# Optimization experiments

Measured on AMD Instinct MI355X. Metric: run time of the kernel, lower is better.

The kernel has to match this reference:

```python
import jax, jax.numpy as jnp
from jax import lax
import numpy as np


D_MODEL = 1024
BATCH = 8
SEQ = 4096
DEPTH = 4

GRID_W = 64
CTX_LEN = 256
MIXER_KINDS = ('rwkv7', 'rglru', 'natten')
RMS_EPS = 1e-6

RW_HEAD_DIM = 64
RW_HEADS = D_MODEL // RW_HEAD_DIM
RW_LORA = 64
RW_GN_EPS = 64e-5

LRU_WIDTH = 1408
LRU_BLOCKS = 16
LRU_BLOCK_DIM = LRU_WIDTH // LRU_BLOCKS
LRU_CONV = 4
LRU_C = 8.0

NA_HEAD_DIM = 64
NA_HEADS = D_MODEL // NA_HEAD_DIM
NA_WIDTH = NA_HEADS * NA_HEAD_DIM
WIN_H = 8
WIN_W = 16
ROPE_THETA = 10000.0


def rms_norm(x, g, eps=RMS_EPS):
    xf = x.astype(jnp.float32)
    xf = xf * lax.rsqrt(jnp.mean(xf * xf, axis=-1, keepdims=True) + eps)
    return xf.astype(x.dtype) * g


def centred_shift(h):
    prev = jnp.pad(h[:, :-1], ((0, 0), (1, 0), (0, 0)))
    nxt = jnp.pad(h[:, 1:], ((0, 0), (0, 1), (0, 0)))
    return 0.5 * (prev + nxt)


def rwkv7_project(h, p):
    B, T, D = h.shape
    heads = lambda t: t.reshape(B, T, RW_HEADS, RW_HEAD_DIM)
    xx = centred_shift(h) - h
    mu = p['mu']
    xr, xw, xk, xv, xa, xg = [h + xx * mu[j] for j in range(6)]
    w_in = p['w_in']
    r = heads(xr @ w_in[0])
    k = heads(xk @ w_in[1])
    v = heads(xv @ w_in[2])
    gate = jax.nn.silu(xg @ w_in[3])
    k_k = p['k_ka'][0].reshape(RW_HEADS, RW_HEAD_DIM)
    k_a = p['k_ka'][1].reshape(RW_HEADS, RW_HEAD_DIM)
    kkf = (k * k_k).astype(jnp.float32)
    kk = (kkf / jnp.maximum(jnp.sqrt(jnp.sum(kkf * kkf, -1, keepdims=True)), 1e-12)).astype(k.dtype)
    b0, down, up = p['lora_b0'], p['lora_down'], p['lora_up']
    decay, a, k_dir = [], [], []
    for d in range(2):
        w_log = -jax.nn.softplus(-(b0[d, 0] + jnp.tanh(xw @ down[d, 0]) @ up[d, 0])) - 0.5
        a_d = heads(jax.nn.sigmoid(b0[d, 1] + (xa @ down[d, 1]) @ up[d, 1]))
        decay.append(heads(jnp.exp(-jnp.exp(w_log))))
        a.append(a_d)
        k_dir.append(k * (1.0 + (a_d - 1.0) * k_a))
    return dict(r=r, v=v, kk=kk, decay=decay, a=a, k=k_dir, gate=gate)


def rwkv7_scan(proj, d, s0, reverse):
    def step(S, inp):
        r_t, w_t, k_t, kk_t, a_t, v_t = inp
        sa = jnp.einsum('bhvk,bhk->bhv', S, -kk_t)
        S = (S * w_t[:, :, None, :] + sa[..., None] * (kk_t * a_t)[:, :, None, :]
             + v_t[..., None] * k_t[:, :, None, :])
        return S, jnp.einsum('bhvk,bhk->bhv', S, r_t)
    xs = tuple(jnp.moveaxis(t, 1, 0) for t in
               (proj['r'], proj['decay'][d], proj['k'][d], proj['kk'], proj['a'][d], proj['v']))
    s_final, ys = lax.scan(step, s0, xs, reverse=reverse)
    return jnp.moveaxis(ys, 0, 1), s_final


def rwkv7_output(proj, y, p):
    B, T, H, Dh = y.shape
    yf = y.astype(jnp.float32)
    mean = jnp.mean(yf, -1, keepdims=True)
    var = jnp.mean(jnp.square(yf - mean), -1, keepdims=True)
    yn = ((yf - mean) * lax.rsqrt(var + RW_GN_EPS)).astype(y.dtype).reshape(B, T, H * Dh)
    yn = yn * p['gn'][0] + p['gn'][1]
    r, v, r_k = proj['r'], proj['v'], p['r_k']
    bonus = (jnp.sum(r * proj['k'][0] * r_k, -1, keepdims=True)
             + jnp.sum(r * proj['k'][1] * r_k, -1, keepdims=True)) * v
    return ((yn + bonus.reshape(B, T, H * Dh)) * proj['gate']) @ p['w_out']


def rwkv7_mixer(h_l, h_c, p, ctx_out):
    proj_c = rwkv7_project(h_c, p)
    proj_l = rwkv7_project(h_l, p)
    s0 = jnp.zeros((h_l.shape[0], RW_HEADS, RW_HEAD_DIM, RW_HEAD_DIM), h_l.dtype)
    ys_c, ys_l = [], []
    for d in range(2):
        rev = d == 1
        y_c, s_c = rwkv7_scan(proj_c, d, s0, rev)
        y_l, _ = rwkv7_scan(proj_l, d, s_c, rev)
        ys_c.append(y_c)
        ys_l.append(y_l)
    out_l = rwkv7_output(proj_l, ys_l[0] + ys_l[1], p)
    out_c = rwkv7_output(proj_c, ys_c[0] + ys_c[1], p) if ctx_out else None
    return out_l, out_c


def depthwise_conv_centred(x, w, b):
    T = x.shape[1]
    xp = jnp.pad(x, ((0, 0), (LRU_CONV // 2, LRU_CONV - 1 - LRU_CONV // 2), (0, 0)))
    out = b + xp[:, 0:T] * w[0]
    for j in range(1, LRU_CONV):
        out = out + xp[:, j:j + T] * w[j]
    return out


def block_diag(x, w, b):
    B, T, _ = x.shape
    xb = x.reshape(B, T, LRU_BLOCKS, LRU_BLOCK_DIM)
    return jnp.einsum('btnc,ncd->btnd', xb, w).reshape(B, T, LRU_WIDTH) + b


def rglru_coeffs(x, p, d):
    r = jax.nn.sigmoid(block_diag(x, p['gate_w'][d, 0], p['gate_b'][d, 0]))
    i = jax.nn.sigmoid(block_diag(x, p['gate_w'][d, 1], p['gate_b'][d, 1]))
    log_a = -LRU_C * r * jax.nn.softplus(-p['lam'][d])
    a = jnp.exp(log_a)
    b = jnp.sqrt(-jnp.expm1(2.0 * log_a)) * (i * x)
    return a, b


def linear_scan(a, b, h0, reverse):
    def combine(e1, e2):
        a1, b1 = e1
        a2, b2 = e2
        return a1 * a2, a2 * b1 + b2
    a_cum, b_cum = lax.associative_scan(combine, (a, b), axis=1, reverse=reverse)
    h = a_cum * h0[:, None, :] + b_cum
    final = h[:, 0] if reverse else h[:, -1]
    return h, final


def rglru_mixer(h_l, h_c, p, ctx_out):
    def pre(h):
        z = h @ p['w_in']
        xr, g = z[..., :LRU_WIDTH], z[..., LRU_WIDTH:]
        return depthwise_conv_centred(xr, p['conv_w'], p['conv_b']), jax.nn.silu(g)
    x_c, g_c = pre(h_c)
    x_l, g_l = pre(h_l)
    h0 = jnp.zeros((h_l.shape[0], LRU_WIDTH), h_l.dtype)
    hs_c, hs_l = [], []
    for d in range(2):
        rev = d == 1
        a, b = rglru_coeffs(x_c, p, d)
        hc, hc_final = linear_scan(a, b, h0, rev)
        a, b = rglru_coeffs(x_l, p, d)
        hl, _ = linear_scan(a, b, hc_final, rev)
        hs_c.append(hc)
        hs_l.append(hl)
    out_l = ((hs_l[0] + hs_l[1]) * g_l) @ p['w_out']
    out_c = ((hs_c[0] + hs_c[1]) * g_c) @ p['w_out'] if ctx_out else None
    return out_l, out_c


def axial_rope(x, row, col):
    half = x.shape[-1] // 2
    nfreq = half // 2
    inv = ROPE_THETA ** (-jnp.arange(nfreq, dtype=jnp.float32) / nfreq)
    def rot(xp, pos):
        ang = pos.astype(jnp.float32)[:, None] * inv
        cos = jnp.cos(ang)[None, :, None, :]
        sin = jnp.sin(ang)[None, :, None, :]
        x1, x2 = xp[..., :nfreq], xp[..., nfreq:]
        return jnp.concatenate([x1 * cos - x2 * sin, x1 * sin + x2 * cos], -1).astype(x.dtype)
    return jnp.concatenate([rot(x[..., :half], row), rot(x[..., half:], col)], -1)


def natten_mixer(h_l, h_c, p, ctx_out):
    B, T, _ = h_l.shape
    rows = T // GRID_W
    kh = min(WIN_H, rows)
    H, Dh = NA_HEADS, NA_HEAD_DIM
    scale = Dh ** -0.5

    def project(h):
        n = h.shape[1]
        q, k, v, g = jnp.split(h @ p['w_in'], 4, axis=-1)
        q = rms_norm(q.reshape(B, n, H, Dh), p['qk_g'][0])
        k = rms_norm(k.reshape(B, n, H, Dh), p['qk_g'][1])
        return q, k, v.reshape(B, n, H, Dh), jax.nn.silu(g)

    q_c, k_c, v_c, g_c = project(h_c)
    q_l, k_l, v_l, g_l = project(h_l)
    pos = jnp.arange(T)
    row, col = pos // GRID_W, pos % GRID_W
    q_rot = axial_rope(q_l, row, col)
    k_rot = axial_rope(k_l, row, col)
    to_rows = lambda t: jnp.moveaxis(t.reshape(B, rows, GRID_W, H, Dh), 1, 0)
    k_grid = k_rot.reshape(B, rows, GRID_W, H, Dh)
    v_grid = v_l.reshape(B, rows, GRID_W, H, Dh)

    cols = np.arange(GRID_W)
    c_start = np.clip(cols - WIN_W // 2, 0, GRID_W - WIN_W)
    col_ok = (cols[None, :] >= c_start[:, None]) & (cols[None, :] < c_start[:, None] + WIN_W)
    col_ok = jnp.asarray(col_ok)[:, None, :]
    dc_idx = np.clip(cols[None, :] - cols[:, None] + WIN_W - 1, 0, 2 * WIN_W - 2)
    n_band = kh * GRID_W

    def row_block(args):
        r, q_r, q_p = args
        start = jnp.clip(r - kh // 2, 0, rows - kh)
        k_band = lax.dynamic_slice_in_dim(k_grid, start, kh, axis=1)
        v_band = lax.dynamic_slice_in_dim(v_grid, start, kh, axis=1)
        s_band = jnp.einsum('bqhd,bikhd->bhqik', q_r, k_band).astype(jnp.float32) * scale
        dr_idx = start + jnp.arange(kh) - r + WIN_H - 1
        bias = p['rpb'][:, dr_idx[None, :, None], dc_idx[:, None, :]]
        s_band = jnp.where(col_ok, s_band + bias.astype(jnp.float32), -jnp.inf)
        s_band = s_band.reshape(B, H, GRID_W, n_band)
        s_ctx = jnp.einsum('bqhd,bchd->bhqc', q_p, k_c).astype(jnp.float32) * scale
        prob = jax.nn.softmax(jnp.concatenate([s_band, s_ctx], -1), axis=-1).astype(v_l.dtype)
        o = jnp.einsum('bhqj,bjhd->bqhd', prob[..., :n_band], v_band.reshape(B, n_band, H, Dh))
        return o + jnp.einsum('bhqc,bchd->bqhd', prob[..., n_band:], v_c)

    o = lax.map(row_block, (jnp.arange(rows), to_rows(q_rot), to_rows(q_l)))
    o = jnp.moveaxis(o, 0, 1).reshape(B, T, NA_WIDTH)
    out_l = (o * g_l) @ p['w_out']
    out_c = None
    if ctx_out:
        s = jnp.einsum('bqhd,bkhd->bhqk', q_c, k_c).astype(jnp.float32) * scale
        prob = jax.nn.softmax(s, axis=-1).astype(v_c.dtype)
        o_c = jnp.einsum('bhqk,bkhd->bqhd', prob, v_c).reshape(B, h_c.shape[1], NA_WIDTH)
        out_c = (o_c * g_c) @ p['w_out']
    return out_l, out_c


MIXERS = {'rwkv7': rwkv7_mixer, 'rglru': rglru_mixer, 'natten': natten_mixer}


def layer_forward(x, ctx, c_act, cctx_act, p, kind, ctx_out):
    mod_l = c_act @ p['ada_w'] + p['ada_b']
    mod_c = cctx_act @ p['ada_w'] + p['ada_b']
    shift_l, scale_l, gate_l = jnp.split(mod_l[:, None, :], 3, axis=-1)
    shift_c, scale_c, gate_c = jnp.split(mod_c, 3, axis=-1)
    h_l = rms_norm(x, p['norm_g']) * (1.0 + scale_l) + shift_l
    h_c = rms_norm(ctx, p['norm_g']) * (1.0 + scale_c) + shift_c
    y_l, y_c = MIXERS[kind](h_l, h_c, p, ctx_out)
    x = x + gate_l * y_l
    if ctx_out:
        ctx = ctx + gate_c * y_c
    return x, ctx


def _normal(key, shape, scale):
    return scale * jax.random.normal(key, shape, jnp.float32)


def _ada_params(ks, pre):
    return {
        pre + 'norm_g': 1.0 + _normal(ks[0], (D_MODEL,), 0.02),
# ... rest of the reference not shown
```

## Files before the change

kernel.hip:

```cpp
#include <hip/hip_runtime.h>
#include <hip/hip_cooperative_groups.h>
#include <cstdio>
#include <cstdint>
namespace cg = cooperative_groups;

#ifndef N_LAUNCH_MODE
#define N_LAUNCH_MODE 1
#endif

typedef unsigned short bf16_t;
typedef short bf16x8 __attribute__((ext_vector_type(8)));
typedef float f32x4 __attribute__((ext_vector_type(4)));
typedef float f32x16 __attribute__((ext_vector_type(16)));
typedef float f32x2 __attribute__((ext_vector_type(2)));
typedef unsigned u32x4 __attribute__((ext_vector_type(4)));
typedef unsigned u32x2 __attribute__((ext_vector_type(2)));

#define DEVI __device__ __forceinline__

constexpr int D = 1024, NB = 8, SEQ = 4096, CTX = 256;
constexpr int ML = NB * SEQ;
constexpr int MC = NB * CTX;
constexpr int MT = ML + MC;
constexpr int LW = 1408;
constexpr int NTHR = 512;
constexpr int NPHASE = 21;
constexpr int LDS_BYTES = 163840;
__device__ constexpr int REP[21] = {1,1,1,1,1,1,1,1,1,1,1,1,1,1,1,1,1,1,1,1,1};

constexpr size_t SZ_ACT = (size_t)MT * 1024 * 2;
constexpr size_t OFF_MOD = 0;
constexpr size_t OFF_W0IN = 524288;
constexpr size_t SZ_RWIN = (size_t)4352 * 1024 * 2;
constexpr size_t SZ_RWUP = (size_t)4 * 1024 * 64 * 2;
constexpr size_t SZ_SQ = (size_t)1024 * 1024 * 2;
constexpr size_t OFF_W0UP = OFF_W0IN + SZ_RWIN;
constexpr size_t OFF_W0OUT = OFF_W0UP + SZ_RWUP;
constexpr size_t OFF_W3IN = OFF_W0OUT + SZ_SQ;
constexpr size_t OFF_W3UP = OFF_W3IN + SZ_RWIN;
constexpr size_t OFF_W3OUT = OFF_W3UP + SZ_RWUP;
constexpr size_t OFF_W1IN = OFF_W3OUT + SZ_SQ;
constexpr size_t OFF_W1G = OFF_W1IN + (size_t)2816 * 1024 * 2;
constexpr size_t OFF_W1OUT = OFF_W1G + (size_t)16 * 4 * 96 * 96 * 2;
constexpr size_t OFF_W2IN = OFF_W1OUT + (size_t)1024 * 1408 * 2;
constexpr size_t OFF_W2OUT = OFF_W2IN + (size_t)4096 * 1024 * 2;
constexpr size_t OFF_XC = OFF_W2OUT + SZ_SQ;
constexpr size_t OFF_BON = OFF_XC + (size_t)MC * 1024 * 4;
constexpr size_t OFF_BIG = OFF_BON + (size_t)2 * MT * 16 * 4;
constexpr size_t OFF_HB = OFF_BIG;
constexpr size_t OFF_A0 = OFF_BIG + SZ_ACT;
constexpr size_t OFF_A1 = OFF_A0 + SZ_ACT;
constexpr size_t OFF_A2 = OFF_A1 + SZ_ACT;
constexpr size_t OFF_A3 = OFF_A2 + SZ_ACT;
constexpr size_t OFF_A4 = OFF_A3 + SZ_ACT;
constexpr size_t OFF_WD = OFF_A4 + SZ_ACT;
constexpr size_t OFF_AD = OFF_WD + (size_t)MT * 128 * 2;
constexpr size_t WS_END = OFF_AD + (size_t)MT * 128 * 2;
constexpr size_t SZ_LRU = (size_t)MT * LW * 2;
constexpr size_t OFF_HS0 = OFF_BIG;
constexpr size_t OFF_XR = OFF_BIG + SZ_LRU;
constexpr size_t OFF_GG = OFF_XR + SZ_LRU;
constexpr size_t OFF_HS1 = OFF_GG + SZ_LRU;
static_assert(OFF_HS1 + SZ_LRU <= WS_END, "lru overlay");
static_assert(WS_END <= (size_t)536870912, "ws");

struct Params {
  const float* in[45];
  float* out;
  char* ws;
  int ph_lo, ph_hi;
};

DEVI u32x4 mk4(unsigned a, unsigned b, unsigned c, unsigned d) { u32x4 r = {a, b, c, d}; return r; }
DEVI float bf_lo(unsigned u) { return __uint_as_float(u << 16); }
DEVI float bf_hi(unsigned u) { return __uint_as_float(u & 0xffff0000u); }
DEVI float bf2f(bf16_t h) { return __uint_as_float(((unsigned)h) << 16); }
DEVI unsigned pk_bf16(float lo, float hi) { unsigned r; asm("v_cvt_pk_bf16_f32 %0, %1, %2" : "=v"(r) : "v"(lo), "v"(hi)); return r; }
DEVI bf16_t f2bf(float f) { return (bf16_t)(pk_bf16(f, 0.f) & 0xffffu); }
DEVI float wave_sum(float v) {
#pragma unroll
  for (int o = 32; o; o >>= 1) v += __shfl_xor(v, o);
  return v;
}
DEVI float sigmoidf_(float x) { return __builtin_amdgcn_rcpf(1.f + __expf(-x)); }
DEVI float siluf_(float x) { return x * __builtin_amdgcn_rcpf(1.f + __expf(-x)); }
DEVI float softplusf_(float x) { return fmaxf(x, 0.f) + __logf(1.f + __expf(-fabsf(x))); }
DEVI f32x16 mfma32(u32x4 a, u32x4 b, f32x16 c) {
  return __builtin_amdgcn_mfma_f32_32x32x16_bf16(__builtin_bit_cast(bf16x8, a), __builtin_bit_cast(bf16x8, b), c, 0, 0, 0);
}
DEVI f32x4 mfma16(u32x4 a, u32x4 b, f32x4 c) {
  return __builtin_amdgcn_mfma_f32_16x16x32_bf16(__builtin_bit_cast(bf16x8, a), __builtin_bit_cast(bf16x8, b), c, 0, 0, 0);
}
template <int CTRL> DEVI float dpp_f(float v) {
  return __int_as_float(__builtin_amdgcn_update_dpp(0, __float_as_int(v), CTRL, 0xf, 0xf, true));
}
DEVI float sum8(float v) {
  v += dpp_f<0xB1>(v);
  v += dpp_f<0x4E>(v);
  v += dpp_f<0x141>(v);
  return v;
}

struct TJob { const float* src; int K, N; bf16_t* dst; int ldd; };

DEVI TJob get_tjob(const Params& p, int j) {
  TJob t;
  if (j < 26) {
    const int l = j / 13, jj = j % 13;
    const int ib = l ? 33 : 4;
    bf16_t* win = (bf16_t*)(p.ws + (l ? OFF_W3IN : OFF_W0IN));
    bf16_t* wup = (bf16_t*)(p.ws + (l ? OFF_W3UP : OFF_W0UP));
    bf16_t* wout = (bf16_t*)(p.ws + (l ? OFF_W3OUT : OFF_W0OUT));
    if (jj < 4) { t.src = p.in[ib + 3] + (size_t)jj * 1048576; t.K = 1024; t.N = 1024; t.dst = win + (size_t)jj * 1048576; t.ldd = 1024; }
    else if (jj < 8) { const int idx = jj - 4, d = idx >> 1, kind = idx & 1;
      t.src = p.in[ib + 6] + (size_t)idx * 65536; t.K = 1024; t.N = 64; t.dst = win + (size_t)(4096 + kind * 128 + d * 64) * 1024; t.ldd = 1024; }
    else if (jj < 12) { const int idx = jj - 8;
      t.src = p.in[ib + 7] + (size_t)idx * 65536; t.K = 64; t.N = 1024; t.dst = wup + (size_t)idx * 65536; t.ldd = 64; }
    else { t.src = p.in[ib + 11]; t.K = 1024; t.N = 1024; t.dst = wout; t.ldd = 1024; }
  } else if (j == 26) { t.src = p.in[19]; t.K = 1024; t.N = 2816; t.dst = (bf16_t*)(p.ws + OFF_W1IN); t.ldd = 1024; }
  else if (j == 27) { t.src = p.in[25]; t.K = 1408; t.N = 1024; t.dst = (bf16_t*)(p.ws + OFF_W1OUT); t.ldd = 1408; }
  else if (j == 28) { t.src = p.in[29]; t.K = 1024; t.N = 4096; t.dst = (bf16_t*)(p.ws + OFF_W2IN); t.ldd = 1024; }
  else { t.src = p.in[32]; t.K = 1024; t.N = 1024; t.dst = (bf16_t*)(p.ws + OFF_W2OUT); t.ldd = 1024; }
  return t;
}

__device__ __forceinline__ void phase0(const Params& p, char* lds) {
  const int tid = threadIdx.x;
  {
    bf16_t* wg = (bf16_t*)(p.ws + OFF_W1G);
    const float* gw = p.in[22];
    const int total = 16 * 4 * 96 * 96;
    for (int e = blockIdx.x * NTHR + tid; e < total; e += gridDim.x * NTHR) {
      const int k = e % 96, n = (e / 96) % 96, dg = (e / 9216) & 3, blk = e / 36864;
      float v = 0.f;
      if (k < 88 && n < 88) v = gw[((size_t)(dg * 16 + blk) * 88 + k) * 88 + n];
      wg[e] = f2bf(v);
    }
  }
  constexpr int N_MOD_ITEMS = 96;
  constexpr int N_TILES = 5152;
  float* act = (float*)lds;
  float* red = (float*)(lds + 36864);
  float* tl = (float*)lds;
  for (int item = blockIdx.x; item < N_MOD_ITEMS + N_TILES; item += gridDim.x) {
    __syncthreads();
    if (item < N_MOD_ITEMS) {
      const int L = item / 24, nc = item % 24;
      const int ib = (L == 0) ? 4 : (L == 1) ? 16 : (L == 2) ? 26 : 33;
      const float* ada_w = p.in[ib + 1];
      const float* ada_b = p.in[ib + 2];
      for (int e = tid; e < 9 * 1024; e += NTHR) {
        const int i = e >> 10, k = e & 1023;
        const float c = (i < 8) ? p.in[1][i * 1024 + k] : p.in[3][k];
        act[e] = siluf_(c);
      }
      __syncthreads();
      const int kq = tid >> 7, nl = tid & 127, n = nc * 128 + nl;
      float acc[9];
#pragma unroll
      for (int i = 0; i < 9; ++i) acc[i] = 0.f;
      for (int k = kq * 256; k < kq * 256 + 256; ++k) {
        const float w = ada_w[(size_t)k * 3072 + n];
#pragma unroll
        for (int i = 0; i < 9; ++i) acc[i] += act[i * 1024 + k] * w;
      }
#pragma unroll
      for (int i = 0; i < 9; ++i) red[(kq * 9 + i) * 128 + nl] = acc[i];
      __syncthreads();
      float* mod = (float*)(p.ws + OFF_MOD) + (size_t)L * 9 * 3072;
      for (int e = tid; e < 9 * 128; e += NTHR) {
        const int i = e >> 7, c = e & 127;
        const float s = red[(0 * 9 + i) * 128 + c] + red[(1 * 9 + i) * 128 + c] + red[(2 * 9 + i) * 128 + c] + red[(3 * 9 + i) * 128 + c];
        mod[i * 3072 + nc * 128 + c] = s + ada_b[nc * 128 + c];
      }
    } else {
      int t = item - N_MOD_ITEMS;
      int j = 0;
      TJob job = get_tjob(p, 0);
      for (;;) {
        const int nt = (job.K >> 6) * (job.N >> 6);
        if (t < nt) break;
        t -= nt; ++j; job = get_tjob(p, j);
      }
      const int ntn = job.N >> 6;
      const int k0 = (t / ntn) * 64, n0 = (t % ntn) * 64;
// ... 121 lines not shown
  const int nslots = gridDim.x >> 3, xcd = bid & 7, slot = bid >> 3;
  const int gm = 4 * ntiles;
  for (int chunk = xcd; chunk * nslots < total; chunk += 8) {
    const int tile = chunk * nslots + slot;
    if (tile >= total) break;
    const int grp = tile / gm, rem = tile - grp * gm;
    const int mt = grp * 4 + (rem & 3), nt = rem >> 2;
    const int m0 = mt * 256, n0 = n_base + nt * 128;
    __syncthreads();
    al.stage(sMu, n0);
    f32x16 acc[2][2];
#pragma unroll
    for (int a = 0; a < 2; ++a)
#pragma unroll
      for (int b = 0; b < 2; ++b)
#pragma unroll
        for (int r = 0; r < 16; ++r) acc[a][b][r] = 0.f;
    typename AL::Regs ar[4];
    u32x4 br[2];
#pragma unroll
    for (int i = 0; i < 4; ++i) al.issue(ar[i], m0 + ldrow + 64 * i, ldk);
#pragma unroll
    for (int i = 0; i < 2; ++i) br[i] = *(const u32x4*)(Bt + (size_t)(n0 + ldrow + 64 * i) * K + ldk);
    __syncthreads();
#pragma unroll
    for (int i = 0; i < 4; ++i) *(u32x4*)(sA + (ldrow + 64 * i) * 72 + ldk) = al.finish(ar[i], sMu, ldk);
#pragma unroll
    for (int i = 0; i < 2; ++i) *(u32x4*)(sB + (ldrow + 64 * i) * 72 + ldk) = br[i];
    __syncthreads();
    for (int kt = 0; kt < nk; ++kt) {
      const int cur = kt & 1;
      const bool more = (kt + 1) < nk;
      const int k0n = (kt + 1) * 64 + ldk;
      if (more) {
#pragma unroll
        for (int i = 0; i < 4; ++i) al.issue(ar[i], m0 + ldrow + 64 * i, k0n);
#pragma unroll
        for (int i = 0; i < 2; ++i) br[i] = *(const u32x4*)(Bt + (size_t)(n0 + ldrow + 64 * i) * K + k0n);
      }
      __builtin_amdgcn_sched_barrier(0);
      const bf16_t* a_ = sA + cur * (256 * 72);
      const bf16_t* b_ = sB + cur * (128 * 72);
#pragma unroll
      for (int kk = 0; kk < 4; ++kk) {
        u32x4 af[2], bfr[2];
#pragma unroll
        for (int mi = 0; mi < 2; ++mi) af[mi] = *(const u32x4*)(a_ + (wm * 64 + mi * 32 + l31) * 72 + kk * 16 + lh * 8);
#pragma unroll
        for (int ni = 0; ni < 2; ++ni) bfr[ni] = *(const u32x4*)(b_ + (wn * 64 + ni * 32 + l31) * 72 + kk * 16 + lh * 8);
#pragma unroll
        for (int mi = 0; mi < 2; ++mi)
#pragma unroll
          for (int ni = 0; ni < 2; ++ni) acc[mi][ni] = mfma32(bfr[ni], af[mi], acc[mi][ni]);
      }
      __builtin_amdgcn_sched_barrier(0);
      if (more) {
        bf16_t* an = sA + (cur ^ 1) * (256 * 72);
        bf16_t* bn = sB + (cur ^ 1) * (128 * 72);
#pragma unroll
        for (int i = 0; i < 4; ++i) *(u32x4*)(an + (ldrow + 64 * i) * 72 + ldk) = al.finish(ar[i], sMu, k0n);
#pragma unroll
        for (int i = 0; i < 2; ++i) *(u32x4*)(bn + (ldrow + 64 * i) * 72 + ldk) = br[i];
      }
      __syncthreads();
    }
#pragma unroll
    for (int mi = 0; mi < 2; ++mi)
#pragma unroll
      for (int ni = 0; ni < 2; ++ni)
#pragma unroll
        for (int q = 0; q < 4; ++q) {
          const int row = m0 + wm * 64 + mi * 32 + l31;
          const int col = n0 + wn * 64 + ni * 32 + 8 * q + 4 * lh;
          f32x4 v = {acc[mi][ni][4 * q], acc[mi][ni][4 * q + 1], acc[mi][ni][4 * q + 2], acc[mi][ni][4 * q + 3]};
          ep(row, col, v);
        }
  }
}


template <class AL, class EP>
__device__ __forceinline__ void gemm256_phase(char* lds, const bf16_t* __restrict__ Bt, int K, int mtiles, int ntiles, const AL al, const EP ep) {
  bf16_t* sA = (bf16_t*)lds;
  bf16_t* sB = (bf16_t*)(lds + 40960);
  float* sMu = (float*)(lds + 81920);
  const int tid = threadIdx.x, lane = tid & 63, wv = tid >> 6, wm = wv >> 1, wn = wv & 1;
  const int l31 = lane & 31, lh = lane >> 5;
  const int nk = K >> 5;
  const int ldrow = tid >> 2, ldk = (tid & 3) * 8;
  const int total = mtiles * ntiles;
  const int nslots = gridDim.x >> 3, xcd = blockIdx.x & 7, slot = blockIdx.x >> 3;
  const int gm = 4 * ntiles;
  for (int chunk = xcd; chunk * nslots < total; chunk += 8) {
    const int tile = chunk * nslots + slot;
    if (tile >= total) break;
    const int grp = tile / gm, rem = tile - grp * gm;
    const int mt = grp * 4 + (rem & 3), nt = rem >> 2;
    const int m0 = mt * 256, n0 = nt * 256;
    __syncthreads();
    al.stage(sMu, n0);
    f32x16 acc[2][4];
#pragma unroll
    for (int a = 0; a < 2; ++a)
#pragma unroll
      for (int b = 0; b < 4; ++b)
#pragma unroll
        for (int r = 0; r < 16; ++r) acc[a][b][r] = 0.f;
    typename AL::Regs ar[2];
    u32x4 br[2];
#pragma unroll
    for (int i = 0; i < 2; ++i) al.issue(ar[i], m0 + ldrow + 128 * i, ldk);
#pragma unroll
    for (int i = 0; i < 2; ++i) br[i] = *(const u32x4*)(Bt + (size_t)(n0 + ldrow + 128 * i) * K + ldk);
    __syncthreads();
#pragma unroll
    for (int i = 0; i < 2; ++i) *(u32x4*)(sA + (ldrow + 128 * i) * 40 + ldk) = al.finish(ar[i], sMu, ldk);
#pragma unroll
    for (int i = 0; i < 2; ++i) *(u32x4*)(sB + (ldrow + 128 * i) * 40 + ldk) = br[i];
    __syncthreads();
    for (int kt = 0; kt < nk; ++kt) {
      const int cur = kt & 1;
      const bool more = (kt + 1) < nk;
      const int k0n = (kt + 1) * 32 + ldk;
      if (more) {
#pragma unroll
        for (int i = 0; i < 2; ++i) al.issue(ar[i], m0 + ldrow + 128 * i, k0n);
#pragma unroll
        for (int i = 0; i < 2; ++i) br[i] = *(const u32x4*)(Bt + (size_t)(n0 + ldrow + 128 * i) * K + k0n);
      }
      __builtin_amdgcn_sched_barrier(0);
      const bf16_t* a_ = sA + cur * (256 * 40);
      const bf16_t* b_ = sB + cur * (256 * 40);
#pragma unroll
      for (int kk = 0; kk < 2; ++kk) {
        u32x4 af[2];
#pragma unroll
        for (int mi = 0; mi < 2; ++mi) af[mi] = *(const u32x4*)(a_ + (wm * 64 + mi * 32 + l31) * 40 + kk * 16 + lh * 8);
#pragma unroll
        for (int ni = 0; ni < 4; ++ni) {
          const u32x4 bfr = *(const u32x4*)(b_ + (wn * 128 + ni * 32 + l31) * 40 + kk * 16 + lh * 8);
#pragma unroll
          for (int mi = 0; mi < 2; ++mi) acc[mi][ni] = mfma32(bfr, af[mi], acc[mi][ni]);
        }
      }
      __builtin_amdgcn_sched_barrier(0);
      if (more) {
        bf16_t* an = sA + (cur ^ 1) * (256 * 40);
        bf16_t* bn = sB + (cur ^ 1) * (256 * 40);
#pragma unroll
        for (int i = 0; i < 2; ++i) *(u32x4*)(an + (ldrow + 128 * i) * 40 + ldk) = al.finish(ar[i], sMu, k0n);
#pragma unroll
        for (int i = 0; i < 2; ++i) *(u32x4*)(bn + (ldrow + 128 * i) * 40 + ldk) = br[i];
      }
      __syncthreads();
    }
#pragma unroll
    for (int mi = 0; mi < 2; ++mi)
#pragma unroll
      for (int ni = 0; ni < 4; ++ni) {
#pragma unroll
        for (int q = 0; q < 4; ++q) {
          const int row = m0 + wm * 64 + mi * 32 + l31;
          const int col = n0 + wn * 128 + ni * 32 + 8 * q + 4 * lh;
          f32x4 v = {acc[mi][ni][4 * q], acc[mi][ni][4 * q + 1], acc[mi][ni][4 * q + 2], acc[mi][ni][4 * q + 3]};
          ep(row, col, v);
        }
        __builtin_amdgcn_sched_barrier(0);
      }
  }
}

DEVI void st_bf16x4(bf16_t* p, f32x4 v) { u32x2 o; o.x = pk_bf16(v[0], v[1]); o.y = pk_bf16(v[2], v[3]); *(u32x2*)p = o; }

struct EpRwkvIn {
  bf16_t *R, *K, *V, *G, *WD, *AD;
  DEVI void operator()(int row, int col, f32x4 v) const {
    const int grp = col >> 10;
    if (grp < 4) {
      const int c = col & 1023;
      bf16_t* dst = grp == 0 ? R : grp == 1 ? K : grp == 2 ? V : G;
      if (grp == 3) { v[0] = siluf_(v[0]); v[1] = siluf_(v[1]); v[2] = siluf_(v[2]); v[3] = siluf_(v[3]); }
      st_bf16x4(dst + (size_t)row * 1024 + c, v);
    } else {
      const int c = col - 4096;
      if (c < 128) {
#pragma unroll
        for (int i = 0; i < 4; ++i) { const float t = __expf(2.f * v[i]); v[i] = 1.f - 2.f / (t + 1.f); }
        st_bf16x4(WD + (size_t)row * 128 + c, v);
      } else st_bf16x4(AD + (size_t)row * 128 + (c - 128), v);
    }
  }
};
struct EpRes {
  const float* xl_src; const float* xc_src; float* xl_dst; float* xc_dst; const float* modL;
  DEVI void operator()(int row, int col, f32x4 v) const {
    const bool lat = row < ML;
    const size_t off = lat ? (size_t)row * 1024 + col : (size_t)(row - ML) * 1024 + col;
    const float* src = (lat ? xl_src : xc_src) + off;
    float* dst = (lat ? xl_dst : xc_dst) + off;
    const f32x4 g = *(const f32x4*)(modL + (lat ? (row >> 12) : 8) * 3072 + 2048 + col);
    f32x4 x = *(const f32x4*)src;
    x += g * v;
    *(f32x4*)dst = x;
  }
};
struct EpLruIn {
  bf16_t *XR, *GG;
  DEVI void operator()(int row, int col, f32x4 v) const {
    if (col < LW) st_bf16x4(XR + (size_t)row * LW + col, v);
    else { v[0] = siluf_(v[0]); v[1] = siluf_(v[1]); v[2] = siluf_(v[2]); v[3] = siluf_(v[3]); st_bf16x4(GG + (size_t)row * LW + (col - LW), v); }
  }
};
struct EpNatIn {
  bf16_t *Q, *K, *VT, *G;
  DEVI void operator()(int row, int col, f32x4 v) const {
    const int grp = col >> 10, c = col & 1023;
    if (grp == 0) st_bf16x4(Q + (size_t)row * 1024 + c, v);
    else if (grp == 1) st_bf16x4(K + (size_t)row * 1024 + c, v);
    else if (grp == 3) { v[0] = siluf_(v[0]); v[1] = siluf_(v[1]); v[2] = siluf_(v[2]); v[3] = siluf_(v[3]); st_bf16x4(G + (size_t)row * 1024 + c, v); }
    else {
      unsigned idx, T;
      if (row < ML) { const unsigned b = row >> 12, t = row & 4095; T = 4096u; idx = ((b * 1024u + (unsigned)c) << 12) + t; }
      else { const unsigned r2 = row - ML; const unsigned b = r2 >> 8, t = r2 & 255; T = 256u; idx = (unsigned)ML * 1024u + ((b * 1024u + (unsigned)c) << 8) + t; }
#pragma unroll
      for (int i = 0; i < 4; ++i) VT[idx + (unsigned)i * T] = f2bf(v[i]);
    }
  }
};

constexpr int SSTR = 388;
DEVI int rwkv_row(int b, int d, int s) {
  if (s < 256) return ML + b * 256 + (d ? 255 - s : s);
  const int t = s - 256;
  return b * 4096 + (d ? 4095 - t : t);
}
// ... 520 lines not shown
#pragma unroll
      for (int ks = 0; ks < 4; ++ks) qf[qt][ks] = *(const u32x4*)(Q + (size_t)(qrow0 + qt * 32 + l31) * 1024 + h * 64 + ks * 16 + 8 * lh);
    for (int kc = 0; kc < 8; ++kc) {
      const bf16_t* kbase = Kb + (size_t)(ML + b * 256 + kc * 32) * 1024 + h * 64;
      const bf16_t* vtb = VTC + (size_t)(b * 16 + h) * 64 * 256 + kc * 32;
      attn_chunk<false>(st, qf, kbase, vtb, 256, rpbs, 0, 0, lane);
    }
    if (lat) {
#pragma unroll
      for (int qt = 0; qt < 2; ++qt)
#pragma unroll
        for (int ks = 0; ks < 4; ++ks) qf[qt][ks] = *(const u32x4*)(QR + (size_t)(qrow0 + qt * 32 + l31) * 1024 + h * 64 + ks * 16 + 8 * lh);
      const int start = min(max(r - 4, 0), 56);
      for (int i = 0; i < 16; ++i) {
        const int kr = start + (i >> 1), half = i & 1;
        const bf16_t* kbase = Kb + (size_t)(b * 4096 + kr * 64 + half * 32) * 1024 + h * 64;
        const bf16_t* vtb = VT + (size_t)(b * 16 + h) * 64 * 4096 + kr * 64 + half * 32;
        attn_chunk<true>(st, qf, kbase, vtb, 4096, rpbs, h * 15 + (kr - r + 7), half, lane);
      }
    }
#pragma unroll
    for (int qt = 0; qt < 2; ++qt) {
      const float lt = st.l[qt] + __shfl_xor(st.l[qt], 32);
      const float inv = 1.f / lt;
      bf16_t* grow = G + (size_t)(qrow0 + qt * 32 + l31) * 1024 + h * 64;
#pragma unroll
      for (int dt = 0; dt < 2; ++dt)
#pragma unroll
        for (int q4 = 0; q4 < 4; ++q4) {
          bf16_t* gp = grow + dt * 32 + 8 * q4 + 4 * lh;
          const u32x2 gv = *(const u32x2*)gp;
          u32x2 o;
          o.x = pk_bf16(st.O[qt][dt][4 * q4] * inv * bf_lo(gv.x), st.O[qt][dt][4 * q4 + 1] * inv * bf_hi(gv.x));
          o.y = pk_bf16(st.O[qt][dt][4 * q4 + 2] * inv * bf_lo(gv.y), st.O[qt][dt][4 * q4 + 3] * inv * bf_hi(gv.y));
          *(u32x2*)gp = o;
        }
    }
  }
}

template <int ph>
__device__ __forceinline__ void run_phase(const Params& p, char* lds) {
  char* ws = p.ws;
  const float* MOD = (const float*)(ws + OFF_MOD);
  float* XC = (float*)(ws + OFF_XC);
  bf16_t* HB = (bf16_t*)(ws + OFF_HB);
  bf16_t* A0 = (bf16_t*)(ws + OFF_A0); bf16_t* A1 = (bf16_t*)(ws + OFF_A1); bf16_t* A2 = (bf16_t*)(ws + OFF_A2);
  bf16_t* A3 = (bf16_t*)(ws + OFF_A3); bf16_t* A4 = (bf16_t*)(ws + OFF_A4);
  bf16_t* WD = (bf16_t*)(ws + OFF_WD); bf16_t* AD = (bf16_t*)(ws + OFF_AD);
  float* BON = (float*)(ws + OFF_BON);
  if (ph == 0) { phase0(p, lds); return; }
  constexpr int layer = (ph - 1) / 5, sub = (ph - 1) % 5;
  const float* modL = MOD + (size_t)layer * 9 * 3072;
  const float* xl_cur = layer == 0 ? p.in[0] : p.out;
  const float* xc_cur = layer == 0 ? p.in[2] : XC;
  if (layer == 0 || layer == 3) {
    const int ib = layer ? 33 : 4;
    const bf16_t* WIN = (const bf16_t*)(ws + (layer ? OFF_W3IN : OFF_W0IN));
    const bf16_t* WUP = (const bf16_t*)(ws + (layer ? OFF_W3UP : OFF_W0UP));
    const bf16_t* WOUT = (const bf16_t*)(ws + (layer ? OFF_W3OUT : OFF_W0OUT));
    if (sub == 0) norm_phase<true>(xl_cur, xc_cur, p.in[ib], modL, HB, A4);
    else if (sub == 1) { ALMix al{HB, A4, p.in[ib + 4]}; EpRwkvIn ep{A0, A1, A2, A3, WD, AD}; gemm256_phase(lds, WIN, 1024, MT / 256, 16, al, ep); gemm_phase(lds, WIN, 1024, MT / 256, 2, al, ep, 4096, true); }
    else if (sub == 2) rwkv_scan_phase(lds, A0, A1, A2, WD, AD, WUP, p.in[ib + 5], p.in[ib + 8], p.in[ib + 9], HB, A4, BON);
    else if (sub == 3) rwkv_post_phase(HB, A4, A2, A3, BON, p.in[ib + 10], layer == 3 ? ML : MT);
    else { ALPlain al{A3, 1024}; EpRes ep{xl_cur, xc_cur, p.out, XC, modL}; gemm256_phase(lds, WOUT, 1024, (layer == 3 ? ML : MT) / 256, 4, al, ep); }
  } else if (layer == 1) {
    bf16_t* HS0 = (bf16_t*)(ws + OFF_HS0); bf16_t* XR = (bf16_t*)(ws + OFF_XR); bf16_t* GG = (bf16_t*)(ws + OFF_GG); bf16_t* HS1 = (bf16_t*)(ws + OFF_HS1);
    if (sub == 0) norm_phase<false>(xl_cur, xc_cur, p.in[16], modL, HB, nullptr);
    else if (sub == 1) { ALPlain al{HB, 1024}; EpLruIn ep{XR, GG}; gemm256_phase(lds, (const bf16_t*)(ws + OFF_W1IN), 1024, MT / 256, 11, al, ep); }
    else if (sub == 2) rglru_phase(lds, XR, (const bf16_t*)(ws + OFF_W1G), p.in[20], p.in[21], p.in[23], p.in[24], HS0, HS1);
    else if (sub == 3) lru_z_phase(HS0, HS1, GG);
    else { ALPlain al{GG, LW}; EpRes ep{xl_cur, xc_cur, p.out, XC, modL}; gemm256_phase(lds, (const bf16_t*)(ws + OFF_W1OUT), LW, MT / 256, 4, al, ep); }
  } else {
    if (sub == 0) norm_phase<false>(xl_cur, xc_cur, p.in[26], modL, HB, nullptr);
    else if (sub == 1) { ALPlain al{HB, 1024}; EpNatIn ep{A0, A1, A2, A3}; gemm256_phase(lds, (const bf16_t*)(ws + OFF_W2IN), 1024, MT / 256, 16, al, ep); }
    else if (sub == 2) nat_qk_phase(A0, A1, A4, p.in[30]);
    else if (sub == 3) natten_phase(lds, A0, A4, A1, A2, A3, p.in[31]);
    else { ALPlain al{A3, 1024}; EpRes ep{xl_cur, xc_cur, p.out, XC, modL}; gemm256_phase(lds, (const bf16_t*)(ws + OFF_W2OUT), 1024, MT / 256, 4, al, ep); }
  }
}

__global__ void __launch_bounds__(NTHR) mega_kernel(Params p) {
  __shared__ __attribute__((aligned(16))) char lds[LDS_BYTES];
  cg::grid_group grid = cg::this_grid();
#define PHASE(k) if (p.ph_lo <= k && k < p.ph_hi) { for (int rep = 0; rep < REP[k]; ++rep) { run_phase<k>(p, lds); if (rep + 1 < REP[k] || k + 1 < p.ph_hi) grid.sync(); } }
  PHASE(0) PHASE(1) PHASE(2) PHASE(3) PHASE(4) PHASE(5) PHASE(6) PHASE(7) PHASE(8) PHASE(9) PHASE(10)
  PHASE(11) PHASE(12) PHASE(13) PHASE(14) PHASE(15) PHASE(16) PHASE(17) PHASE(18) PHASE(19) PHASE(20)
#undef PHASE
}

extern "C" void kernel_launch(void* const* d_in, const int* in_sizes, int n_in, void* d_out, int out_size, void* d_ws, size_t ws_size,
                              hipStream_t stream) {
  static int grid_blocks = 0;
  if (!grid_blocks) {
    int dev = 0, cus = 0, per_cu = 0;
    hipGetDevice(&dev);
    hipDeviceGetAttribute(&cus, hipDeviceAttributeMultiprocessorCount, dev);
    hipOccupancyMaxActiveBlocksPerMultiprocessor(&per_cu, mega_kernel, NTHR, 0);
    if (per_cu < 1) { fprintf(stderr, "occupancy query returned %d\n", per_cu); per_cu = 1; }
    if (per_cu > 1) per_cu = 1;
    grid_blocks = cus * per_cu;
    if (n_in != 45 || ws_size < WS_END) fprintf(stderr, "unexpected n_in %d / ws %zu (need %zu)\n", n_in, ws_size, (size_t)WS_END);
  }
  Params p{};
  for (int i = 0; i < 45; ++i) p.in[i] = (const float*)d_in[i];
  p.out = (float*)d_out;
  p.ws = (char*)d_ws;
#if N_LAUNCH_MODE == 1
  p.ph_lo = 0; p.ph_hi = NPHASE;
  void* args[] = {&p};
  hipError_t e = hipLaunchCooperativeKernel((void*)mega_kernel, dim3(grid_blocks), dim3(NTHR), args, 0, stream);
  if (e != hipSuccess) fprintf(stderr, "cooperative launch failed: %s (grid %d)\n", hipGetErrorString(e), grid_blocks);
#else
  for (int ph = 0; ph < NPHASE; ++ph) {
    p.ph_lo = ph; p.ph_hi = ph + 1;
    hipLaunchKernelGGL(mega_kernel, dim3(grid_blocks), dim3(NTHR), 0, stream, p);
  }
#endif
}
```

Baseline: 7.112 ms.

## Add hierarchical XCD grid barrier and deepen GEMM K-tile to 64

Replaces the cooperative-groups grid.sync between phases (after phase 0) with a custom two-level barrier: blocks first count up within their XCC, then one leader per XCC arrives at a top-level counter. This is meant to cut cross-die atomic traffic and sync latency. Separately, the 256x256 GEMM now uses a K-step of 64 instead of 32, with a wider LDS layout (row stride 72) and twice the register staging, halving the number of k-iterations and syncthreads. The trade-offs are more LDS and register use, a spin barrier with timeout fallbacks that could fail silently, and a per-launch memset of the barrier words.

```diff
diff --git a/kernel.hip b/kernel.hip
--- a/kernel.hip
+++ b/kernel.hip
@@ -25,11 +25,12 @@
 constexpr int LW = 1408;
 constexpr int NTHR = 512;
 constexpr int NPHASE = 21;
-constexpr int LDS_BYTES = 163840;
+constexpr int LDS_BYTES = 163840 - 16;
 __device__ constexpr int REP[21] = {1,1,1,1,1,1,1,1,1,1,1,1,1,1,1,1,1,1,1,1,1};
 
 constexpr size_t SZ_ACT = (size_t)MT * 1024 * 2;
 constexpr size_t OFF_MOD = 0;
+constexpr size_t OFF_BAR = 458752;
 constexpr size_t OFF_W0IN = 524288;
 constexpr size_t SZ_RWIN = (size_t)4352 * 1024 * 2;
 constexpr size_t SZ_RWUP = (size_t)4 * 1024 * 64 * 2;
@@ -101,6 +102,76 @@
   return v;
 }
 
+#define XB_TMO      128
+#define XB_XCNT(j)  (256  + 64 * (j))
+#define XB_XSUB(j)  (1280 + 64 * (j))
+#define XB_XGEN(j)  (2304 + 64 * (j))
+#define XB_TOP      3328
+#define XB_TOPGEN   3392
+#define XCD_BAR_WORDS 3456
+#define XB_SPIN_CAP (1u << 18)
+#define LAS __attribute__((address_space(3)))
+
+__device__ __forceinline__ unsigned xb_ld(unsigned* p)              { return __hip_atomic_load(p, __ATOMIC_RELAXED, __HIP_MEMORY_SCOPE_AGENT); }
+__device__ __forceinline__ unsigned xb_add(unsigned* p, unsigned v) { return __hip_atomic_fetch_add(p, v, __ATOMIC_RELAXED, __HIP_MEMORY_SCOPE_AGENT); }
+__device__ __forceinline__ unsigned xb_xcc_id() { return (unsigned)__builtin_amdgcn_s_getreg((3 << 11) | 20) & 0xFu; }
+#define XB_SPIN(cond, bar) do { unsigned _sp = 0; while (cond) { __builtin_amdgcn_s_sleep(1); \
+    if ((++_sp & 255u) == 0u) { if (xb_ld(&(bar)[XB_TMO])) break; if (_sp > XB_SPIN_CAP) { atomicAdd(&(bar)[XB_TMO], 1u); break; } } } } while (0)
+
+struct XcdBarrier {
+    unsigned* bar; unsigned x;
+    volatile LAS unsigned* st;
+};
+
+__device__ __forceinline__ XcdBarrier xcd_barrier_post(unsigned* bar, volatile LAS unsigned* st) {
+    XcdBarrier b; b.bar = bar; b.x = xb_xcc_id(); b.st = st;
+    if (threadIdx.x == 0) (void)xb_add(&bar[XB_XCNT(b.x)], 1u);
+    return b;
+}
+__device__ __forceinline__ void xcd_barrier_complete(unsigned* bar, unsigned x, unsigned& nloc, unsigned& nx) {
+    const unsigned G = gridDim.x * gridDim.y * gridDim.z;
+    unsigned sum, cnt, mine, sp = 0u;
+    for (;;) {
+        sum = 0u; cnt = 0u; mine = 0u;
+#pragma unroll
+        for (unsigned j = 0; j < 16; ++j) { const unsigned c = xb_ld(&bar[XB_XCNT(j)]); sum += c; cnt += (c > 0u) ? 1u : 0u; mine = (j == x) ? c : mine; }
+        if (sum == G) break;
+        __builtin_amdgcn_s_sleep(1);
+        if ((++sp & 255u) == 0u) { if (xb_ld(&bar[XB_TMO])) break; if (sp > XB_SPIN_CAP) { atomicAdd(&bar[XB_TMO], 1u); break; } }
+    }
+    nloc = mine > 0u ? mine : 1u; nx = cnt > 0u ? cnt : 1u;
+}
+
+__device__ __forceinline__ void xcd_barrier(const XcdBarrier& b) {
+    asm volatile("s_waitcnt vmcnt(0)" ::: "memory");
+    __syncthreads();
+    if (threadIdx.x == 0) {
+        unsigned* bar = b.bar;
+        __builtin_amdgcn_s_waitcnt(0);
+        unsigned nloc = b.st[0], nx = b.st[1];
+        if (nloc == 0u) { xcd_barrier_complete(bar, b.x, nloc, nx); b.st[0] = nloc; b.st[1] = nx; }
+        const unsigned old = xb_add(&bar[XB_XSUB(b.x)], 1u);
+        const unsigned gen = old / nloc;
+        if (old + 1u == (gen + 1u) * nloc) {
+            __builtin_amdgcn_fence(__ATOMIC_RELEASE, "agent");
+            asm volatile("s_waitcnt vmcnt(0)" ::: "memory");
+            const unsigned og = xb_add(&bar[XB_TOP], 1u);
+            const unsigned tg = og / nx;
+            if (og + 1u == (tg + 1u) * nx) xb_add(&bar[XB_TOPGEN], 1u);
+            else XB_SPIN(xb_ld(&bar[XB_TOPGEN]) == tg, bar);
+            __builtin_amdgcn_fence(__ATOMIC_ACQUIRE, "agent");
+            xb_add(&bar[XB_XGEN(b.x)], 1u);
+            asm volatile("s_waitcnt vmcnt(0)" ::: "memory");
+        } else {
+            XB_SPIN(xb_ld(&bar[XB_XGEN(b.x)]) == gen, bar);
+            __builtin_amdgcn_fence(__ATOMIC_ACQUIRE, "agent");
+            asm volatile("s_waitcnt vmcnt(0)" ::: "memory");
+        }
+    }
+    __syncthreads();
+}
+
+
 struct TJob { const float* src; int K, N; bf16_t* dst; int ldd; };
 
 DEVI TJob get_tjob(const Params& p, int j) {
@@ -388,12 +459,12 @@
 template <class AL, class EP>
 __device__ __forceinline__ void gemm256_phase(char* lds, const bf16_t* __restrict__ Bt, int K, int mtiles, int ntiles, const AL al, const EP ep) {
   bf16_t* sA = (bf16_t*)lds;
-  bf16_t* sB = (bf16_t*)(lds + 40960);
-  float* sMu = (float*)(lds + 81920);
+  bf16_t* sB = (bf16_t*)(lds + 73728);
+  float* sMu = (float*)(lds + 147456);
   const int tid = threadIdx.x, lane = tid & 63, wv = tid >> 6, wm = wv >> 1, wn = wv & 1;
   const int l31 = lane & 31, lh = lane >> 5;
-  const int nk = K >> 5;
-  const int ldrow = tid >> 2, ldk = (tid & 3) * 8;
+  const int nk = K >> 6;
+  const int ldrow = tid >> 3, ldk = (tid & 7) * 8;
   const int total = mtiles * ntiles;
   const int nslots = gridDim.x >> 3, xcd = blockIdx.x & 7, slot = blockIdx.x >> 3;
   const int gm = 4 * ntiles;
@@ -412,51 +483,51 @@
       for (int b = 0; b < 4; ++b)
 #pragma unroll
         for (int r = 0; r < 16; ++r) acc[a][b][r] = 0.f;
-    typename AL::Regs ar[2];
-    u32x4 br[2];
-#pragma unroll
-    for (int i = 0; i < 2; ++i) al.issue(ar[i], m0 + ldrow + 128 * i, ldk);
-#pragma unroll
-    for (int i = 0; i < 2; ++i) br[i] = *(const u32x4*)(Bt + (size_t)(n0 + ldrow + 128 * i) * K + ldk);
+    typename AL::Regs ar[4];
+    u32x4 br[4];
+#pragma unroll
+    for (int i = 0; i < 4; ++i) al.issue(ar[i], m0 + ldrow + 64 * i, ldk);
+#pragma unroll
+    for (int i = 0; i < 4; ++i) br[i] = *(const u32x4*)(Bt + (size_t)(n0 + ldrow + 64 * i) * K + ldk);
     __syncthreads();
 #pragma unroll
-    for (int i = 0; i < 2; ++i) *(u32x4*)(sA + (ldrow + 128 * i) * 40 + ldk) = al.finish(ar[i], sMu, ldk);
-#pragma unroll
-    for (int i = 0; i < 2; ++i) *(u32x4*)(sB + (ldrow + 128 * i) * 40 + ldk) = br[i];
+    for (int i = 0; i < 4; ++i) *(u32x4*)(sA + (ldrow + 64 * i) * 72 + ldk) = al.finish(ar[i], sMu, ldk);
+#pragma unroll
+    for (int i = 0; i < 4; ++i) *(u32x4*)(sB + (ldrow + 64 * i) * 72 + ldk) = br[i];
     __syncthreads();
     for (int kt = 0; kt < nk; ++kt) {
       const int cur = kt & 1;
       const bool more = (kt + 1) < nk;
-      const int k0n = (kt + 1) * 32 + ldk;
+      const int k0n = (kt + 1) * 64 + ldk;
       if (more) {
 #pragma unroll
-        for (int i = 0; i < 2; ++i) al.issue(ar[i], m0 + ldrow + 128 * i, k0n);
-#pragma unroll
-        for (int i = 0; i < 2; ++i) br[i] = *(const u32x4*)(Bt + (size_t)(n0 + ldrow + 128 * i) * K + k0n);
+        for (int i = 0; i < 4; ++i) al.issue(ar[i], m0 + ldrow + 64 * i, k0n);
+#pragma unroll
+        for (int i = 0; i < 4; ++i) br[i] = *(const u32x4*)(Bt + (size_t)(n0 + ldrow + 64 * i) * K + k0n);
       }
       __builtin_amdgcn_sched_barrier(0);
-      const bf16_t* a_ = sA + cur * (256 * 40);
-      const bf16_t* b_ = sB + cur * (256 * 40);
-#pragma unroll
-      for (int kk = 0; kk < 2; ++kk) {
+      const bf16_t* a_ = sA + cur * (256 * 72);
+      const bf16_t* b_ = sB + cur * (256 * 72);
+#pragma unroll
+      for (int kk = 0; kk < 4; ++kk) {
         u32x4 af[2];
 #pragma unroll
-        for (int mi = 0; mi < 2; ++mi) af[mi] = *(const u32x4*)(a_ + (wm * 64 + mi * 32 + l31) * 40 + kk * 16 + lh * 8);
+        for (int mi = 0; mi < 2; ++mi) af[mi] = *(const u32x4*)(a_ + (wm * 64 + mi * 32 + l31) * 72 + kk * 16 + lh * 8);
 #pragma unroll
         for (int ni = 0; ni < 4; ++ni) {
-          const u32x4 bfr = *(const u32x4*)(b_ + (wn * 128 + ni * 32 + l31) * 40 + kk * 16 + lh * 8);
+          const u32x4 bfr = *(const u32x4*)(b_ + (wn * 128 + ni * 32 + l31) * 72 + kk * 16 + lh * 8);
 #pragma unroll
           for (int mi = 0; mi < 2; ++mi) acc[mi][ni] = mfma32(bfr, af[mi], acc[mi][ni]);
         }
       }
       __builtin_amdgcn_sched_barrier(0);
       if (more) {
-        bf16_t* an = sA + (cur ^ 1) * (256 * 40);
-        bf16_t* bn = sB + (cur ^ 1) * (256 * 40);
-#pragma unroll
-        for (int i = 0; i < 2; ++i) *(u32x4*)(an + (ldrow + 128 * i) * 40 + ldk) = al.finish(ar[i], sMu, k0n);
-#pragma unroll
-        for (int i = 0; i < 2; ++i) *(u32x4*)(bn + (ldrow + 128 * i) * 40 + ldk) = br[i];
+        bf16_t* an = sA + (cur ^ 1) * (256 * 72);
+        bf16_t* bn = sB + (cur ^ 1) * (256 * 72);
+#pragma unroll
+        for (int i = 0; i < 4; ++i) *(u32x4*)(an + (ldrow + 64 * i) * 72 + ldk) = al.finish(ar[i], sMu, k0n);
+#pragma unroll
+        for (int i = 0; i < 4; ++i) *(u32x4*)(bn + (ldrow + 64 * i) * 72 + ldk) = br[i];
       }
       __syncthreads();
     }
@@ -1143,8 +1214,12 @@
 
 __global__ void __launch_bounds__(NTHR) mega_kernel(Params p) {
   __shared__ __attribute__((aligned(16))) char lds[LDS_BYTES];
+  __shared__ u32x4 xb_words;
   cg::grid_group grid = cg::this_grid();
-#define PHASE(k) if (p.ph_lo <= k && k < p.ph_hi) { for (int rep = 0; rep < REP[k]; ++rep) { run_phase<k>(p, lds); if (rep + 1 < REP[k] || k + 1 < p.ph_hi) grid.sync(); } }
+  if (threadIdx.x == 0) xb_words = (u32x4){0u, 0u, 0u, 0u};
+  __syncthreads();
+  const XcdBarrier xb = xcd_barrier_post((unsigned*)(p.ws + OFF_BAR), (volatile LAS unsigned*)&xb_words);
+#define PHASE(k) if (p.ph_lo <= k && k < p.ph_hi) { for (int rep = 0; rep < REP[k]; ++rep) { run_phase<k>(p, lds); if (rep + 1 < REP[k] || k + 1 < p.ph_hi) { if (k == 0) grid.sync(); else xcd_barrier(xb); } } }
   PHASE(0) PHASE(1) PHASE(2) PHASE(3) PHASE(4) PHASE(5) PHASE(6) PHASE(7) PHASE(8) PHASE(9) PHASE(10)
   PHASE(11) PHASE(12) PHASE(13) PHASE(14) PHASE(15) PHASE(16) PHASE(17) PHASE(18) PHASE(19) PHASE(20)
 #undef PHASE
@@ -1167,6 +1242,7 @@
   for (int i = 0; i < 45; ++i) p.in[i] = (const float*)d_in[i];
   p.out = (float*)d_out;
   p.ws = (char*)d_ws;
+  (void)hipMemsetAsync((char*)d_ws + OFF_BAR, 0, XCD_BAR_WORDS * 4, stream);
 #if N_LAUNCH_MODE == 1
   p.ph_lo = 0; p.ph_hi = NPHASE;
   void* args[] = {&p};
```

Result: faster. 6.539 ms (-8.1%).
